# Optimization experiments

Hardware: AMD Instinct MI355X
Metric: run time of the kernel (lower is better)

Reference implementation:

```python
import math
import jax
import jax.numpy as jnp
from jax import lax
import numpy as np

D_MODEL = 2048
BATCH = 1
SEQ = 16384
DEPTH = 4

MEM_LEN = 256
EPS = 1e-6
DN_HEADS = 8
DN_DK = 128
DN_DV = 128
DN_CONV = 4
DN_CHUNK = 64
SWA_HEADS = 8
SWA_KV_HEADS = 2
SWA_DH = 64
WINDOW = 128
SB_HEADS = 4
SB_DH = 128
SB_BLOCK = 128
X_HEADS = 4
X_DH = 128
D_FF = 4096
FFN_CONV = 3
N_BRANCH = 3

DN_QK_WIDTH = DN_HEADS * DN_DK
DN_WIDTH = DN_HEADS * DN_DV
SWA_WIDTH = SWA_HEADS * SWA_DH
SWA_KV_WIDTH = SWA_KV_HEADS * SWA_DH
SB_WIDTH = SB_HEADS * SB_DH
X_WIDTH = X_HEADS * X_DH
IN_SIZES = (2 * DN_QK_WIDTH + DN_WIDTH, DN_WIDTH, DN_HEADS, DN_HEADS, SWA_WIDTH, 2 * SWA_KV_WIDTH, 3 * SB_WIDTH, N_BRANCH * D_MODEL)
IN_COLS = sum(IN_SIZES)


def rmsnorm(x, g):
    xf = x.astype(jnp.float32)
    y = xf * lax.rsqrt(jnp.mean(xf * xf, axis=-1, keepdims=True) + EPS)
    return (y * g.astype(jnp.float32)).astype(x.dtype)


def l2norm(x):
    xf = x.astype(jnp.float32)
    return xf * lax.rsqrt(jnp.sum(xf * xf, axis=-1, keepdims=True) + EPS)


def causal_dwconv(x, w):
    width = w.shape[0]
    seq = x.shape[1]
    xp = jnp.pad(x, ((0, 0), (width - 1, 0), (0, 0)))
    out = xp[:, 0:seq] * w[0]
    for i in range(1, width):
        out = out + xp[:, i:i + seq] * w[i]
    return out


def split_cols(t, sizes):
    offsets = [int(o) for o in np.cumsum(sizes)[:-1]]
    return jnp.split(t, offsets, axis=-1)


def alibi_slopes(n):
    return jnp.exp2(-8.0 * (jnp.arange(n, dtype=jnp.float32) + 1.0) / n)


def gated_delta_rule(q, k, v, g, beta):
    bsz, seq, heads, dk = q.shape
    dv = v.shape[-1]
    c = DN_CHUNK
    n = seq // c
    f32 = jnp.float32

    def chunks(t):
        return t.astype(f32).reshape(bsz, n, c, heads, -1).transpose(0, 1, 3, 2, 4)

    qc = chunks(q) * (dk ** -0.5)
    kc = chunks(k)
    vc = chunks(v)
    gc = jnp.cumsum(g.astype(f32).reshape(bsz, n, c, heads).transpose(0, 1, 3, 2), axis=-1)
    bc = beta.astype(f32).reshape(bsz, n, c, heads).transpose(0, 1, 3, 2)[..., None]
    causal = jnp.tril(jnp.ones((c, c), dtype=bool))
    strict = jnp.tril(jnp.ones((c, c), dtype=bool), -1)
    diff = gc[..., :, None] - gc[..., None, :]
    decay = jnp.where(causal, jnp.exp(jnp.where(causal, diff, 0.0)), 0.0)
    kb = kc * bc
    kk = jnp.einsum('bnhid,bnhjd->bnhij', kb, kc) * decay
    t_mat = jnp.eye(c, dtype=f32) + jnp.where(strict, kk, 0.0)
    u = lax.linalg.triangular_solve(t_mat, vc * bc, left_side=True, lower=True, unit_diagonal=True)
    w = lax.linalg.triangular_solve(t_mat, kb * jnp.exp(gc)[..., None], left_side=True, lower=True, unit_diagonal=True)
    qk = jnp.einsum('bnhid,bnhjd->bnhij', qc, kc) * decay
    q_dec = qc * jnp.exp(gc)[..., None]
    k_dec = kc * jnp.exp(gc[..., -1:] - gc)[..., None]
    g_last = jnp.exp(gc[..., -1])

    def step(state, xs):
        qk_n, qd_n, kd_n, u_n, w_n, gl_n = xs
        v_new = u_n - jnp.einsum('bhcd,bhde->bhce', w_n, state)
        o = jnp.einsum('bhcd,bhde->bhce', qd_n, state) + jnp.einsum('bhij,bhje->bhie', qk_n, v_new)
        state = state * gl_n[..., None, None] + jnp.einsum('bhcd,bhce->bhde', kd_n, v_new)
        return state, o

    xs = tuple(jnp.moveaxis(t, 1, 0) for t in (qk, q_dec, k_dec, u, w, g_last))
    state0 = jnp.zeros((bsz, heads, dk, dv), f32)
    _, o = lax.scan(step, state0, xs)
    return o.transpose(1, 0, 3, 2, 4).reshape(bsz, seq, heads, dv)


def sliding_window_gqa(q, k, v, sinks):
    bsz, seq = q.shape[:2]
    n = seq // WINDOW
    grp = SWA_HEADS // SWA_KV_HEADS
    qb = q.reshape(bsz, n, WINDOW, SWA_KV_HEADS, grp, SWA_DH)

    def band(t):
        tb = t.reshape(bsz, n, WINDOW, SWA_KV_HEADS, SWA_DH)
        prev = jnp.pad(tb, ((0, 0), (1, 0), (0, 0), (0, 0), (0, 0)))[:, :-1]
        return jnp.concatenate([prev, tb], axis=2)

    kb = band(k)
    vb = band(v)
    s = jnp.einsum('bnqhgd,bnkhd->bnhgqk', qb, kb).astype(jnp.float32) * (SWA_DH ** -0.5)
    qi = jnp.arange(WINDOW)[:, None]
    kj = jnp.arange(2 * WINDOW)[None, :]
    dist = qi + WINDOW - kj
    blk = jnp.arange(n)[:, None, None]
    valid = (dist >= 0) & (dist < WINDOW) & (blk * WINDOW + kj - WINDOW >= 0)
    slopes = alibi_slopes(SWA_HEADS).reshape(SWA_KV_HEADS, grp)[:, :, None, None]
    s = s - slopes * dist.astype(jnp.float32)
    s = jnp.where(valid[None, :, None, None], s, -jnp.inf)
    sink = sinks.astype(jnp.float32).reshape(SWA_KV_HEADS, grp)[:, :, None, None]
    m = jnp.maximum(jnp.max(s, axis=-1, keepdims=True), sink)
    p = jnp.exp(s - m)
    p = p / (jnp.sum(p, axis=-1, keepdims=True) + jnp.exp(sink - m))
    o = jnp.einsum('bnhgqk,bnkhd->bnqhgd', p.astype(vb.dtype), vb)
    return o.reshape(bsz, seq, SWA_WIDTH)


def stick_breaking_attention(q, k, v):
    bsz, seq, heads, dh = q.shape
    n = seq // SB_BLOCK
    f32 = jnp.float32
    tri_incl = jnp.tril(jnp.ones((SB_BLOCK, SB_BLOCK), f32))
    tri_blocks = jnp.tril(jnp.ones((n, n), f32), -1)
    scale = dh ** -0.5
    outs = []
    for i in range(n):
        nk = i + 1
        length = nk * SB_BLOCK
        q_blk = q[:, i * SB_BLOCK:(i + 1) * SB_BLOCK]
        k_blk = k[:, :length]
        v_blk = v[:, :length]
        z = jnp.einsum('bqhd,bshd->bhqs', q_blk, k_blk).astype(f32) * scale
        qpos = i * SB_BLOCK + jnp.arange(SB_BLOCK)
        valid = jnp.arange(length)[None, :] < qpos[:, None]
        zm = jnp.where(valid, z, -jnp.inf)
        l = jax.nn.log_sigmoid(-zm).reshape(bsz, heads, SB_BLOCK, nk, SB_BLOCK)
        rev_in = jnp.einsum('bhqnj,js->bhqns', l, tri_incl)
        after = jnp.einsum('bhqm,mn->bhqn', jnp.sum(l, axis=-1), tri_blocks[:nk, :nk])
        rev = (rev_in + after[..., None]).reshape(bsz, heads, SB_BLOCK, length)
        a = jnp.exp(zm + rev)
        outs.append(jnp.einsum('bhqs,bshd->bqhd', a.astype(v.dtype), v_blk))
    o = jnp.concatenate(outs, axis=1)
    return o.reshape(bsz, seq, heads * dh)


def hybrid_mixer(xn, w_in, dn_conv, dn_a_log, dn_dt_bias, dn_norm, swa_sinks, w_br_dn, w_br_swa, w_br_sb, w_o):
    bsz, seq, _ = xn.shape
    proj = xn @ w_in
    dn_qkv, dn_z, dn_a, dn_b, swa_q, swa_kv, sb_qkv, gates = split_cols(proj, IN_SIZES)
    dn_qkv = jax.nn.silu(causal_dwconv(dn_qkv, dn_conv))
    q, k, v = split_cols(dn_qkv, (DN_QK_WIDTH, DN_QK_WIDTH, DN_WIDTH))
    q = l2norm(q.reshape(bsz, seq, DN_HEADS, DN_DK))
    k = l2norm(k.reshape(bsz, seq, DN_HEADS, DN_DK))
    v = v.reshape(bsz, seq, DN_HEADS, DN_DV)
    g = -jnp.exp(dn_a_log.astype(jnp.float32)) * jax.nn.softplus(dn_a.astype(jnp.float32) + dn_dt_bias.astype(jnp.float32))
    beta = jax.nn.sigmoid(dn_b.astype(jnp.float32))
    o_dn = gated_delta_rule(q, k, v, g, beta)
    o_dn = rmsnorm(o_dn, dn_norm) * jax.nn.silu(dn_z.reshape(bsz, seq, DN_HEADS, DN_DV).astype(jnp.float32))
    y_dn = o_dn.reshape(bsz, seq, DN_WIDTH).astype(xn.dtype)
    swa_k, swa_v = split_cols(swa_kv, (SWA_KV_WIDTH, SWA_KV_WIDTH))
    y_swa = sliding_window_gqa(swa_q.reshape(bsz, seq, SWA_HEADS, SWA_DH), swa_k.reshape(bsz, seq, SWA_KV_HEADS, SWA_DH), swa_v.reshape(bsz, seq, SWA_KV_HEADS, SWA_DH), swa_sinks)
    sb_q, sb_k, sb_v = split_cols(sb_qkv, (SB_WIDTH, SB_WIDTH, SB_WIDTH))
    y_sb = stick_breaking_attention(sb_q.reshape(bsz, seq, SB_HEADS, SB_DH), sb_k.reshape(bsz, seq, SB_HEADS, SB_DH), sb_v.reshape(bsz, seq, SB_HEADS, SB_DH))
    gate = jax.nn.sigmoid(gates).reshape(bsz, seq, N_BRANCH, D_MODEL)
    merged = gate[:, :, 0] * (y_dn @ w_br_dn) + gate[:, :, 1] * (y_swa @ w_br_swa) + gate[:, :, 2] * (y_sb @ w_br_sb)
    return merged @ w_o


def memory_cross_attention(hn, mem_n, w_xq, w_xkv, w_xo):
    bsz, seq, _ = hn.shape
    q = (hn @ w_xq).reshape(bsz, seq, X_HEADS, X_DH)
    kv = (mem_n @ w_xkv).reshape(bsz, mem_n.shape[1], 2, X_HEADS, X_DH)
    s = jnp.einsum('bqhd,bmhd->bhqm', q, kv[:, :, 0]).astype(jnp.float32) * (X_DH ** -0.5)
    p = jax.nn.softmax(s, axis=-1)
    o = jnp.einsum('bhqm,bmhd->bqhd', p.astype(kv.dtype), kv[:, :, 1])
    return o.reshape(bsz, seq, X_WIDTH) @ w_xo


def conv_ffn(hn, w_up, ffn_conv, w_down):
    up = causal_dwconv(hn @ w_up, ffn_conv)
    gate, val = jnp.split(up, 2, axis=-1)
    return (jax.nn.silu(gate) * val) @ w_down


def setup_inputs(seed: int = 0) -> dict:
    key = jax.random.key(seed)
    ks = jax.random.split(key, 24)
    f32 = jnp.float32

    def dense(k, shape, fan_in):
        return jax.random.normal(k, shape, f32) * (fan_in ** -0.5)

    def gain(k, shape):
        return 1.0 + 0.02 * jax.random.normal(k, shape, f32)

    dt = jnp.exp(jax.random.uniform(ks[6], (DEPTH, DN_HEADS), f32, minval=math.log(1e-3), maxval=math.log(0.1)))
    return {
        'x': jax.random.normal(ks[0], (BATCH, SEQ, D_MODEL), f32),
        'mem': jax.random.normal(ks[1], (BATCH, MEM_LEN, D_MODEL), f32),
        'norm_mix': gain(ks[2], (DEPTH, D_MODEL)),
        'w_in': dense(ks[3], (DEPTH, D_MODEL, IN_COLS), D_MODEL),
        'dn_conv': dense(ks[4], (DEPTH, DN_CONV, 2 * DN_QK_WIDTH + DN_WIDTH), DN_CONV),
        'dn_a_log': jnp.log(jax.random.uniform(ks[5], (DEPTH, DN_HEADS), f32, minval=1.0, maxval=16.0)),
        'dn_dt_bias': dt + jnp.log(-jnp.expm1(-dt)),
        'dn_norm': gain(ks[7], (DEPTH, DN_DV)),
        'swa_sinks': 0.5 * jax.random.normal(ks[8], (DEPTH, SWA_HEADS), f32),
        'w_br_dn': dense(ks[9], (DEPTH, DN_WIDTH, D_MODEL), DN_WIDTH),
        'w_br_swa': dense(ks[10], (DEPTH, SWA_WIDTH, D_MODEL), SWA_WIDTH),
        'w_br_sb': dense(ks[11], (DEPTH, SB_WIDTH, D_MODEL), SB_WIDTH),
        'w_o': dense(ks[12], (DEPTH, D_MODEL, D_MODEL), D_MODEL),
        'norm_xattn': gain(ks[13], (DEPTH, D_MODEL)),
        'norm_mem': gain(ks[14], (DEPTH, D_MODEL)),
        'w_xq': dense(ks[15], (DEPTH, D_MODEL, X_WIDTH), D_MODEL),
        'w_xkv': dense(ks[16], (DEPTH, D_MODEL, 2 * X_WIDTH), D_MODEL),
        'w_xo': dense(ks[17], (DEPTH, X_WIDTH, D_MODEL), X_WIDTH),
        'norm_ffn': gain(ks[18], (DEPTH, D_MODEL)),
        'w_up': dense(ks[19], (DEPTH, D_MODEL, 2 * D_FF), D_MODEL),
        'ffn_conv': dense(ks[20], (DEPTH, FFN_CONV, 2 * D_FF), FFN_CONV),
        'w_down': dense(ks[21], (DEPTH, D_FF, D_MODEL), D_FF),
        'norm_final': gain(ks[22], (D_MODEL,)),
# ... rest of the reference not shown
```

## Files before the change

kernel.hip:

```cpp
#include <hip/hip_runtime.h>
#include <cstdio>
#include <cstdint>

#define GAS __attribute__((address_space(1)))
#define LAS __attribute__((address_space(3)))
typedef unsigned short bf16;
typedef unsigned u32x4 __attribute__((ext_vector_type(4)));
typedef unsigned u32x2 __attribute__((ext_vector_type(2)));
typedef float f32x4 __attribute__((ext_vector_type(4)));
typedef float f32x2 __attribute__((ext_vector_type(2)));
typedef short bf16x8 __attribute__((ext_vector_type(8)));

constexpr int S_ = 16384, D_ = 2048, DEPTH_ = 4, MEML = 256, DFF = 4096;
constexpr int NPROJ = 12800;
constexpr int PC_DNQ = 0, PC_DNK = 1024, PC_DNV = 2048, PC_A = 3072, PC_B = 3080, PC_SBK = 3328, PC_GATE = 3840, PC_Z = 9984,
              PC_SWAQ = 11008, PC_SWAK = 11520, PC_SWAV = 11648, PC_SBQ = 11776, PC_SBV = 12288;
constexpr int NPART_A = 4096, NPART_B = NPROJ - NPART_A;
constexpr int IN_COLS_SRC = 12560;
constexpr float EPS_ = 1e-6f;

constexpr size_t MiB = 1u << 20;
constexpr size_t WS_CTL = 0, CTL_ZERO_BYTES = 1 * MiB;
constexpr size_t WS_WIN = 2 * MiB;
constexpr size_t WS_WUP = 202 * MiB;
// ... 212 lines not shown

struct EpiMerge {
    static constexpr bool PERM = true, AFTER_DRAIN = false, HAS_MID = true;
    const unsigned char* gate; int ldg; bf16_t* mrgb; int ldc;
    __device__ __forceinline__ bool is_mid(int ktiles_done) const { return ktiles_done == 16 || ktiles_done == 24; }
    __device__ __forceinline__ void mid(f32x4 (&acc)[2][2][4][2], const Unit& u, int wr, int wc, int fr, int fq, int ktiles_done) const {
        const int row0 = launder_v(u.pm * BM + wr * 64 + fr), col0 = launder_v(u.pn * BM + wc * 64 + 8 * fq);
        const unsigned char* gnum = gate + (ktiles_done == 16 ? 0 : 2048); const unsigned char* gden = gnum + 2048;
#pragma unroll
        for (int ai = 0; ai < 2; ++ai)
#pragma unroll
          for (int mh = 0; mh < 2; ++mh) {
            u32x2 gn[2][2], gd[2][2];
#pragma unroll
            for (int m2 = 0; m2 < 2; ++m2)
#pragma unroll
                for (int bj = 0; bj < 2; ++bj) { const size_t off = (size_t)(row0 + ai * HALF + (2 * mh + m2) * 16) * ldg + col0 + bj * 32; gn[m2][bj] = *(const u32x2*)(gnum + off); gd[m2][bj] = *(const u32x2*)(gden + off); }
#pragma unroll
            for (int m2 = 0; m2 < 2; ++m2)
#pragma unroll
                for (int bj = 0; bj < 2; ++bj) { const u32x2 a = gn[m2][bj], b = gd[m2][bj]; const int m = 2 * mh + m2;
#define MRG_R(w_, sh_) ((float)(((a.w_) >> (sh_)) & 255u) * __builtin_amdgcn_rcpf((float)(((b.w_) >> (sh_)) & 255u)))
                    acc[ai][bj][m][0][0] *= MRG_R(x, 0); acc[ai][bj][m][0][1] *= MRG_R(x, 8); acc[ai][bj][m][0][2] *= MRG_R(x, 16); acc[ai][bj][m][0][3] *= MRG_R(x, 24);
                    acc[ai][bj][m][1][0] *= MRG_R(y, 0); acc[ai][bj][m][1][1] *= MRG_R(y, 8); acc[ai][bj][m][1][2] *= MRG_R(y, 16); acc[ai][bj][m][1][3] *= MRG_R(y, 24);
#undef MRG_R
                }
          }
    }
    __device__ __forceinline__ void operator()(const f32x4 (&acc)[2][2][4][2], const Unit& u, int wr, int wc, int fr, int fq) const {
        const int row0 = launder_v(u.pm * BM + wr * 64 + fr), col0 = launder_v(u.pn * BM + wc * 64 + 8 * fq);
        const unsigned char* g3 = gate + 4096;
#pragma unroll
        for (int ai = 0; ai < 2; ++ai) {
            u32x2 gw[4][2];
#pragma unroll
            for (int m = 0; m < 4; ++m)
#pragma unroll
                for (int bj = 0; bj < 2; ++bj) gw[m][bj] = *(const u32x2*)(g3 + (size_t)(row0 + ai * HALF + m * 16) * ldg + col0 + bj * 32);
#pragma unroll
            for (int m = 0; m < 4; ++m)
#pragma unroll
                for (int bj = 0; bj < 2; ++bj) { const size_t off = (size_t)(row0 + ai * HALF + m * 16) * ldc + col0 + bj * 32;
                    const u32x2 g2 = gw[m][bj]; const f32x4 a0 = acc[ai][bj][m][0], a1 = acc[ai][bj][m][1];
                    const float k255 = 1.f / 255.f;
                    float v[8];
                    v[0] = (float)(g2.x & 255u) * k255 * a0[0]; v[1] = (float)((g2.x >> 8) & 255u) * k255 * a0[1]; v[2] = (float)((g2.x >> 16) & 255u) * k255 * a0[2]; v[3] = (float)(g2.x >> 24) * k255 * a0[3];
                    v[4] = (float)(g2.y & 255u) * k255 * a1[0]; v[5] = (float)((g2.y >> 8) & 255u) * k255 * a1[1]; v[6] = (float)((g2.y >> 16) & 255u) * k255 * a1[2]; v[7] = (float)(g2.y >> 24) * k255 * a1[3];
                    u32x4 w; w.x = cvt_pk_bf16(v[0], v[1]); w.y = cvt_pk_bf16(v[2], v[3]); w.z = cvt_pk_bf16(v[4], v[5]); w.w = cvt_pk_bf16(v[6], v[7]);
                    *(u32x4*)(mrgb + off) = w; }
        }
    }
};

template <class Epi, class Sched, bool ALIGN_EPI = true>
__device__ __forceinline__ void gemm_phase(PG8_LAS unsigned char* lds, const Gemm g, const Sched& S, const Epi& E) {
    const int tid = launder_v(threadIdx.x), wid = __builtin_amdgcn_readfirstlane(tid >> 6), lane = tid & 63, wr = wid >> 2, wc = wid & 3, fr = lane & 15, fq = lane >> 4;
    const int K = g.K, nt = K / BK;
    unsigned voffA[2], voffB[2];
#pragma unroll
    for (int i = 0; i < 2; ++i) { int R, C; stage_rc(tid * 16 + i * 8192, R, C); const int Rb = 64 * (R >> 5) + perm32(R & 31);
        voffA[i] = (unsigned)(R * g.lda + C) * 2u; voffB[i] = (unsigned)(Rb * g.ldb + C) * 2u; }
    const size_t kstep = (size_t)(BK * 2);
    const size_t hstepA = (size_t)HALF * g.lda * 2, hstepB = (size_t)32 * g.ldb * 2;
    const size_t tstepA = 2 * hstepA, tstepB = (size_t)BM * g.ldb * 2;
    const unsigned ldsw = (unsigned)wid * 1024u;
    const int aoff = lds_byte(wr * 64 + fr, fq * 8), boff = lds_byte(wc * 32 + fr, fq * 8);
#define PG8_SA(b, h) (((b) * 2 + (h)) * HTB)
#define PG8_SB(b, h) ((4 + (b) * 2 + (h)) * HTB)
#define PG8_STAGE(bufoff, gbase, voff) do { _Pragma("unroll") for (int _i = 0; _i < 2; ++_i) \
        __builtin_amdgcn_global_load_lds((const unsigned*)((const char*)(gbase) + (voff)[_i]), (PG8_LAS unsigned*)(lds + (bufoff) + ldsw + _i * 8192), 16, 0, 0); } while (0)
#define PG8_LDA(dst, b, h) do { _Pragma("unroll") for (int m = 0; m < 4; ++m) _Pragma("unroll") for (int k = 0; k < 2; ++k) dst[m][k] = *(const PG8_LAS bf16x8*)(lds + PG8_SA(b, h) + aoff + m * 2048 + k * 1024); } while (0)
#define PG8_LDB(dst, b, h) do { _Pragma("unroll") for (int n = 0; n < 2; ++n) _Pragma("unroll") for (int k = 0; k < 2; ++k) dst[n][k] = *(const PG8_LAS bf16x8*)(lds + PG8_SB(b, h) + boff + n * 2048 + k * 1024); } while (0)
#define PG8_MMA(ai, bj, At, Bt) do { __builtin_amdgcn_s_setprio(1); _Pragma("unroll") for (int m = 0; m < 4; ++m) _Pragma("unroll") for (int n = 0; n < 2; ++n) _Pragma("unroll") for (int k = 0; k < 2; ++k) \
        acc[ai][bj][m][n] = __builtin_amdgcn_mfma_f32_16x16x32_bf16(Bt[n][k], At[m][k], acc[ai][bj][m][n], 0, 0, 0); __builtin_amdgcn_s_setprio(0); } while (0)
#define PG8_WAIT_V(n) asm volatile("s_waitcnt vmcnt(" #n ")" ::: "memory")
#define PG8_WAIT_L(n) asm volatile("s_waitcnt lgkmcnt(" #n ")" ::: "memory")
#define PG8_BAR __builtin_amdgcn_s_barrier()
#define PG8_SCHED __builtin_amdgcn_sched_barrier(0)
    Unit cur, nxt; int ui = 0;
    if (!S.next(0, cur)) return;
    f32x4 acc[2][2][4][2];
#pragma unroll
    for (int a = 0; a < 2; ++a)
#pragma unroll
        for (int b = 0; b < 2; ++b)
#pragma unroll
            for (int m = 0; m < 4; ++m)
#pragma unroll
                for (int n = 0; n < 2; ++n) acc[a][b][m][n] = (f32x4){0.f, 0.f, 0.f, 0.f};
    bf16x8 At[4][2], B0[2][2], B1[2][2];
    const char* cA = (const char*)g.A + (size_t)cur.pm * tstepA; const char* cB = (const char*)g.Bt + (size_t)cur.pn * tstepB;
    S.a_ready(cur);
    PG8_STAGE(PG8_SB(0, 0), cB, voffB); PG8_STAGE(PG8_SB(0, 1), cB + hstepB, voffB); PG8_STAGE(PG8_SA(0, 0), cA, voffA); PG8_STAGE(PG8_SA(0, 1), cA + hstepA, voffA);
    if (wr == 1) PG8_BAR;
    PG8_WAIT_V(2); PG8_BAR;
    PG8_STAGE(PG8_SB(1, 0), cB + kstep, voffB); PG8_STAGE(PG8_SA(1, 0), cA + kstep, voffA); PG8_STAGE(PG8_SB(1, 1), cB + hstepB + kstep, voffB);
    PG8_WAIT_V(6); PG8_BAR;
    for (;;) {
        const bool has_next = S.next(ui + 1, nxt);
        const char* nA = has_next ? (const char*)g.A + (size_t)nxt.pm * tstepA : cA; const char* nB = has_next ? (const char*)g.Bt + (size_t)nxt.pn * tstepB : cB;
        for (int t = 0; t < nt; t += 2) {
            const bool last = (t == nt - 2);
            const char* a1 = cA + (size_t)(t + 1) * kstep;
            const char* a2 = last ? nA : cA + (size_t)(t + 2) * kstep; const char* b2 = last ? nB : cB + (size_t)(t + 2) * kstep;
            const char* a3 = a2 + kstep; const char* b3 = b2 + kstep;
            if (last && has_next) S.a_ready(nxt);
// ... 54 lines not shown
__device__ __forceinline__ XcdBarrier xcd_barrier_post(unsigned* bar, volatile LAS unsigned* st) {
    XcdBarrier b; b.bar = bar; b.x = xb_xcc_id(); b.st = st; b.G = 0;
    if (threadIdx.x == 0) (void)xb_add(&bar[XB_XCNT(b.x)], 1u);
    return b;
}
__device__ __forceinline__ void xcd_barrier_complete(unsigned* bar, unsigned x, unsigned G, unsigned& nloc, unsigned& nx) {
    unsigned sum, cnt, mine, sp = 0u;
    for (;;) {
        sum = 0u; cnt = 0u; mine = 0u;
#pragma unroll
        for (unsigned j = 0; j < 16; ++j) { const unsigned c = xb_ld(&bar[XB_XCNT(j)]); sum += c; cnt += (c > 0u) ? 1u : 0u; mine = (j == x) ? c : mine; }
        if (sum == G) break;
        __builtin_amdgcn_s_sleep(1);
        if ((++sp & 255u) == 0u) { if (xb_ld(&bar[XB_TMO])) break; if (sp > XB_SPIN_CAP) { atomicAdd(&bar[XB_TMO], 1u); break; } }
    }
    nloc = mine > 0u ? mine : 1u; nx = cnt > 0u ? cnt : 1u;
}
__device__ __forceinline__ void xcd_barrier(const XcdBarrier& b) {
    asm volatile("s_waitcnt vmcnt(0)" ::: "memory");
    __syncthreads();
    if (threadIdx.x == 0) {
        unsigned* bar = b.bar;
        __builtin_amdgcn_s_waitcnt(0);
        unsigned nloc = b.st[0], nx = b.st[1];
        if (nloc == 0u) { xcd_barrier_complete(bar, b.x, b.G, nloc, nx); b.st[0] = nloc; b.st[1] = nx; }
        const unsigned old = xb_add(&bar[XB_XSUB(b.x)], 1u);
        const unsigned gen = old / nloc;
        if (old + 1u == (gen + 1u) * nloc) {
            __builtin_amdgcn_fence(__ATOMIC_RELEASE, "agent");
            asm volatile("s_waitcnt vmcnt(0)" ::: "memory");
            const unsigned og = xb_add(&bar[XB_TOP], 1u);
            const unsigned tg = og / nx;
            if (og + 1u == (tg + 1u) * nx) xb_add(&bar[XB_TOPGEN], 1u);
            else XB_SPIN(xb_ld(&bar[XB_TOPGEN]) == tg, bar);
            __builtin_amdgcn_fence(__ATOMIC_ACQUIRE, "agent");
            xb_add(&bar[XB_XGEN(b.x)], 1u);
            asm volatile("s_waitcnt vmcnt(0)" ::: "memory");
        } else {
            XB_SPIN(xb_ld(&bar[XB_XGEN(b.x)]) == gen, bar);
            __builtin_amdgcn_fence(__ATOMIC_ACQUIRE, "agent");
            asm volatile("s_waitcnt vmcnt(0)" ::: "memory");
        }
    }
    __syncthreads();
}

template <int MODE>
__device__ __forceinline__ void transpose_item(const float* __restrict__ W, int K, int Nsrc, bf16* __restrict__ WT, LAS float* scr, int kb, int nb, int lane, const float* __restrict__ gk, int ldw = 0  ) {
    const int k0 = 64 * kb, n0 = 32 * nb;
    const int dstc = n0 + (lane & 31);
    int srcc = dstc;
    if (MODE == 1) srcc = dstc < 3072 ? dstc : (dstc < 3088 ? dstc - 3072 + 4096 : (dstc < 3328 ? -1 : (dstc < 3840 ? dstc - 3328 + 5392 : (dstc < 9984 ? dstc - 3840 + 6416 : (dstc < 11008 ? dstc - 9984 + 3072 :
                          (dstc < 11520 ? dstc - 11008 + 4112 : (dstc < 11776 ? dstc - 11520 + 4624 : (dstc < 12288 ? dstc - 11776 + 4880 : dstc - 12288 + 5904))))))));
    const bool ok = srcc >= 0; const int sc = ok ? srcc : 0;
    const float* wp = W + (size_t)(k0 + (lane >> 5)) * Nsrc + sc;
    float v[32];
#pragma unroll
    for (int i = 0; i < 32; ++i) v[i] = wp[(size_t)(2 * i) * Nsrc];
    if (gk) { float gv[32];
#pragma unroll
        for (int i = 0; i < 32; ++i) gv[i] = gk[k0 + 2 * i + (lane >> 5)];
#pragma unroll
        for (int i = 0; i < 32; ++i) v[i] *= gv[i]; }
#pragma unroll
    for (int i = 0; i < 32; ++i) scr[(2 * i + (lane >> 5)) * 33 + (lane & 31)] = ok ? v[i] : 0.f;
    LDS_WAIT(); asm volatile("" ::: "memory");
    const int c = lane & 7;
#pragma unroll
    for (int j = 0; j < 4; ++j) { const int n = (lane >> 3) + 8 * j; const LAS float* s = scr + (8 * c) * 33 + n;
        u32x4 o; o.x = cvt_pk_bf16(s[0 * 33], s[1 * 33]); o.y = cvt_pk_bf16(s[2 * 33], s[3 * 33]); o.z = cvt_pk_bf16(s[4 * 33], s[5 * 33]); o.w = cvt_pk_bf16(s[6 * 33], s[7 * 33]);
        *(u32x4*)(WT + (size_t)(n0 + n) * (ldw ? ldw : K) + k0 + 8 * c) = o; }
    LDS_WAIT(); asm volatile("" ::: "memory");
}
__device__ __forceinline__ void rms_row_bf16(const float* xrow, const float* g, bf16* orow, int lane) {
    const f32x4* xr = (const f32x4*)xrow + lane; f32x4 v[8]; float s = 0.f;
#pragma unroll
    for (int j = 0; j < 8; ++j) { v[j] = xr[64 * j]; s += (v[j].x * v[j].x + v[j].y * v[j].y) + (v[j].z * v[j].z + v[j].w * v[j].w); }
    const float rstd = rsqrtf(wave_sum(s) * (1.f / D_) + EPS_);
    const f32x4* gr = (const f32x4*)g + lane;
    u32x2* o8 = (u32x2*)orow + lane;
    f32x4 gq[8];
#pragma unroll
    for (int j = 0; j < 8; ++j) gq[j] = gr[64 * j];
#pragma unroll
    for (int j = 0; j < 8; ++j) { const f32x4 gv = gq[j]; u32x2 w; w.x = cvt_pk_bf16(v[j].x * rstd * gv.x, v[j].y * rstd * gv.y); w.y = cvt_pk_bf16(v[j].z * rstd * gv.z, v[j].w * rstd * gv.w); o8[64 * j] = w; }
}
__device__ __forceinline__ void rms_row_f32_inplace(float* xrow, const float* g, int lane) {
    f32x4* xr = (f32x4*)xrow + lane; f32x4 v[8]; float s = 0.f;
#pragma unroll
    for (int j = 0; j < 8; ++j) { v[j] = xr[64 * j]; s += (v[j].x * v[j].x + v[j].y * v[j].y) + (v[j].z * v[j].z + v[j].w * v[j].w); }
    const float rstd = rsqrtf(wave_sum(s) * (1.f / D_) + EPS_);
    const f32x4* gr = (const f32x4*)g + lane;
#pragma unroll
    for (int j = 0; j < 8; ++j) { const f32x4 gv = gr[64 * j]; xr[64 * j] = v[j] * rstd * gv; }
}
__device__ __forceinline__ float red16(float v) { v += __shfl_xor(v, 1); v += __shfl_xor(v, 2); v += __shfl_xor(v, 4); v += __shfl_xor(v, 8); return v; }

typedef float f32x16 __attribute__((ext_vector_type(16)));
typedef __bf16 bf2v __attribute__((ext_vector_type(2)));
__device__ __forceinline__ unsigned pk2(float lo, float hi) { const f32x2 v = {lo, hi}; return __builtin_bit_cast(unsigned, __builtin_convertvector(v, bf2v)); }
#define MFMA16(a, b, c) __builtin_amdgcn_mfma_f32_16x16x32_bf16((a), (b), (c), 0, 0, 0)
#define MFMA32(a, b, c) __builtin_amdgcn_mfma_f32_32x32x16_bf16((a), (b), (c), 0, 0, 0)
constexpr int DU_NKW = 0, DU_QP = 32768, DU_BM = 49152, DU_OP = 81920, DU_BYTES = 98304;
constexpr int P_K = 0, P_Q = 17408, P_VBT = 52736, P_KBGT = 71168, P_KDT = 89600, P_TINV = 108032, P_QK = 117248, P_T11T = 126464, P_M1T = 129024, P_SM = 131584, P_CW = 132096, P_PS = 138240, P_QD = 142336, P_AB = 159744;
constexpr int LDK = 136, LDT = 72, LDL = 68, LDS40 = 40;
__device__ __forceinline__ bf16x8 ldfrag(const LAS bf16* mat, int ld, int row0, int k0, int fr, int fq) { return *(const LAS bf16x8*)(mat + (row0 + fr) * ld + k0 + 8 * fq); }
// ... 637 lines not shown
        }
#pragma unroll
        for (int r = 0; r < 8; ++r) *(u32x4*)(act + (size_t)(t0 + 8 * bt + r) * 4096 + c) = ov[r];
        gp0 = gr[8]; vp0 = vr[8]; gp1 = gr[9]; vp1 = vr[9];
    }
}

__device__ __forceinline__ const void* arg_ptr(int i) {
    const int off = launder_s(i * 8);
    const __attribute__((address_space(4))) char* ka = (const __attribute__((address_space(4))) char*)__builtin_amdgcn_kernarg_segment_ptr();
    return *(const void* const __attribute__((address_space(4)))*)(ka + off);
}
#define AIN(i) ((const float*)arg_ptr(i))
struct Args { const float* in[23]; float* out; unsigned char* ws; };
static_assert(sizeof(Args) == 25 * 8, "Args has no padding");

__global__ void __launch_bounds__(NWAVES * 64, 2) fwd_kernel(Args args) {
    extern __shared__ __attribute__((aligned(16))) unsigned char lds_raw[];
    LAS unsigned char* lds = (LAS unsigned char*)lds_raw;
    const int tid0 = threadIdx.x;
    const int G = gridDim.x, bx = blockIdx.x;
    const int NGW = G * NWAVES;
    unsigned* ctl0 = (unsigned*)((unsigned char*)arg_ptr(24) + WS_CTL);
    for (int u = tid0; u < (LDS_BYTES - LDSCTL_OFF) / 4; u += NWAVES * 64) ((LAS unsigned*)(lds + LDSCTL_OFF))[u] = 0u;
    __syncthreads();
    volatile LAS unsigned* MISC = (volatile LAS unsigned*)(lds + MISC_OFF);
    (void)xcd_barrier_post(ctl0 + CW_BAR, MISC + 8);
    if (bx >= 8) (void)xcd_barrier_post(ctl0 + CW_BAR2, MISC + 10);
#define GRID_BAR() do { XcdBarrier b_; b_.bar = (unsigned*)((unsigned char*)arg_ptr(24) + WS_CTL) + CW_BAR; b_.x = xb_xcc_id(); b_.st = MISC + 8; b_.G = gridDim.x; xcd_barrier(b_); } while (0)
#define SUB_BAR() do { XcdBarrier b_; b_.bar = (unsigned*)((unsigned char*)arg_ptr(24) + WS_CTL) + CW_BAR2; b_.x = xb_xcc_id(); b_.st = MISC + 10; b_.G = gridDim.x - 8; xcd_barrier(b_); } while (0)
#define PHASE_IDS() const int tid = launder_v(threadIdx.x), lane = tid & 63, wave = __builtin_amdgcn_readfirstlane(tid >> 6), gw = bx * NWAVES + wave; (void)lane; (void)gw; (void)tid; WS_PTRS()

#define WS_PTRS() unsigned char* ws = (unsigned char*)arg_ptr(24); float* hbuf = (float*)arg_ptr(23); (void)hbuf; \
    bf16* Win_t = (bf16*)(ws + WS_WIN); bf16* Wup_t = (bf16*)(ws + WS_WUP); bf16* Wdn_t = (bf16*)(ws + WS_WDN); bf16* Wo_t = (bf16*)(ws + WS_WO); \
    bf16* Wbd_t = (bf16*)(ws + WS_WBD); bf16* Wbs_t = (bf16*)(ws + WS_WBS); bf16* Wbb_t = (bf16*)(ws + WS_WBB); \
    bf16* Wxq_t = (bf16*)(ws + WS_WXQ); bf16* Wxkv_t = (bf16*)(ws + WS_WXKV); bf16* Wxo_t = (bf16*)(ws + WS_WXO); \
    bf16* XN = (bf16*)(ws + WS_XN); bf16* PROJ = (bf16*)(ws + WS_PROJ); bf16* UP = (bf16*)(ws + WS_UP); bf16* ACT = (bf16*)(ws + WS_ACT); \
    unsigned char* DPREP = ws + WS_DPREP; bf16* ORAW = (bf16*)(ws + WS_ORAW); bf16* OPB = (bf16*)(ws + WS_OPB); (void)OPB; bf16* Y = (bf16*)(ws + WS_Y); \
    unsigned char* GATES = ws + WS_MRG; (void)GATES; bf16* MRGB = (bf16*)(ws + WS_MRGB); bf16* XQ = (bf16*)(ws + WS_XQ); bf16* XO = (bf16*)(ws + WS_XO); \
    bf16* KV = (bf16*)(ws + WS_KV); bf16* MEMN = (bf16*)(ws + WS_MEMN); float* GL = (float*)(ws + WS_GL); unsigned* ctl = (unsigned*)(ws + WS_CTL); unsigned long long* SSQ = (unsigned long long*)(ws + WS_SSQ); (void)SSQ; \
    (void)Win_t; (void)Wup_t; (void)Wdn_t; (void)Wo_t; (void)Wbd_t; (void)Wbs_t; (void)Wbb_t; (void)Wxq_t; (void)Wxkv_t; (void)Wxo_t; (void)XN; (void)PROJ; (void)UP; (void)ACT; \
    (void)DPREP; (void)ORAW; (void)Y; (void)MRGB; (void)XQ; (void)XO; (void)KV; (void)MEMN; (void)GL; (void)ctl

#define CONVERT_WEIGHTS(LIN, LREST, W0_, NW_) do { \
        LAS float* scr = (LAS float*)(lds + wave * 16384); \
        constexpr int N_IN = 32 * 400, N_UP = 32 * 256, N_DN = 64 * 64, N_O = 32 * 64, N_BD = 16 * 64, N_BS = 8 * 64, N_XQ = 32 * 16, N_XKV = 32 * 32, N_XO = 8 * 64; \
        constexpr int N_REST = N_UP + N_DN + N_O + N_BD + 2 * N_BS + N_XQ + N_XKV + N_XO; \
        const int lin_ = (LIN), lrest_ = (LREST); \
        const int nitems_ = (lin_ >= 0 ? N_IN : 0) + (lrest_ >= 0 ? N_REST : 0); \
        _Pragma("unroll 1") for (int it = (W0_); it < nitems_; it += (NW_)) { \
            int r = it; \
            if (lin_ >= 0) { if (r < N_IN) { const int kb = r / 400, nb = r % 400; \
                transpose_item<1>(AIN(3) + (size_t)lin_ * 2048 * IN_COLS_SRC, 2048, IN_COLS_SRC, Win_t + (size_t)lin_ * NPROJ * 2048, scr, kb, nb, lane, AIN(2) + lin_ * 2048); continue; } r -= N_IN; } \
            TR_CASE(N_UP, 19, 2048, 8192, Wup_t, AIN(18) + lrest_ * 2048) TR_CASE(N_DN, 21, 4096, 2048, Wdn_t, nullptr) TR_CASE(N_O, 12, 2048, 2048, Wo_t, nullptr) TR_CASEW(N_BD, 9, 1024, 2048, 0) \
            TR_CASEW(N_BS, 10, 512, 2048, 1024) TR_CASEW(N_BS, 11, 512, 2048, 1536) TR_CASE(N_XQ, 15, 2048, 512, Wxq_t, AIN(13) + lrest_ * 2048) TR_CASE(N_XKV, 16, 2048, 1024, Wxkv_t, nullptr) TR_CASE(N_XO, 17, 512, 2048, Wxo_t, nullptr) \
        } } while (0)
#define TR_CASEW(NPER, IDX, KK, NN, KOFF) \
            if (r < (NPER)) { const int kb = r / ((NN) / 32), nb = r % ((NN) / 32); \
                transpose_item<0>(AIN(IDX) + (size_t)lrest_ * (KK) * (NN), KK, NN, Wbd_t + (size_t)lrest_ * 2048 * 2048 + (KOFF), scr, kb, nb, lane, nullptr, 2048); continue; } r -= (NPER);
#define TR_CASE(NPER, IDX, KK, NN, DSTP, GK) \
            if (r < (NPER)) { const int kb = r / ((NN) / 32), nb = r % ((NN) / 32); \
                transpose_item<0>(AIN(IDX) + (size_t)lrest_ * (KK) * (NN), KK, NN, (DSTP) + (size_t)lrest_ * (NN) * (KK), scr, kb, nb, lane, GK); continue; } r -= (NPER);
    {
        PHASE_IDS();
        CONVERT_WEIGHTS(0, -1, gw, NGW);
#pragma unroll 1
        for (int m = gw; m < S_; m += NGW) {
            const f32x4* xr = (const f32x4*)(AIN(0) + (size_t)m * D_) + lane; u32x2* o8 = (u32x2*)(XN + (size_t)m * D_) + lane; float ss = 0.f;
            f32x4 xv[8];
#pragma unroll
            for (int j = 0; j < 8; ++j) xv[j] = xr[64 * j];
#pragma unroll
            for (int j = 0; j < 8; ++j) { const f32x4 v = xv[j]; ss += (v.x * v.x + v.y * v.y) + (v.z * v.z + v.w * v.w); u32x2 w; w.x = cvt_pk_bf16(v.x, v.y); w.y = cvt_pk_bf16(v.z, v.w); o8[64 * j] = w; }
            ss = wave_sum(ss); if (lane == 0) SSQ[m] = (unsigned long long)(ss * 1048576.f); }
#pragma unroll 1
        for (int it = gw; it < 4 * MEML; it += NGW) { const int l = it / MEML, m = it % MEML;
            rms_row_bf16(AIN(1) + (size_t)m * D_, AIN(14) + l * D_, MEMN + ((size_t)l * MEML + m) * D_, lane); }
    }
    GRID_BAR();

#pragma unroll 1
    for (int l = 0; l < DEPTH_; ++l) {

        { WS_PTRS(); pg8::Gemm g{XN, Win_t + (size_t)l * NPROJ * D_, S_, NPART_A, D_, D_, D_}; pg8::StaticOrder SO; SO.init(S_, NPART_A, G, bx);
          pg8::EpiProj E{PROJ, NPROJ, SSQ + (size_t)(3 * l) * S_, GATES, PC_GATE, NPART_A};
          pg8::gemm_phase<pg8::EpiProj, pg8::StaticOrder, true>(lds, g, SO, E); }
        GRID_BAR();
        { PHASE_IDS(); float kmax = 0.f;
#pragma unroll 1
          for (int t = gw; t < S_; t += NGW) { const u32x4 r = *(const u32x4*)(PROJ + (size_t)t * NPROJ + PC_SBK + 8 * lane); float ss = dot8(r, r); ss = red16(ss); kmax = fmaxf(kmax, ss); }
          if ((lane & 15) == 0) atomicMax(ctl + CW_KMAX + l * 64 + (lane >> 4), __float_as_uint(kmax));
          const float* convw = AIN(4) + (size_t)l * 4 * 3072; const float* alog = AIN(5) + l * 8; const float* dtb = AIN(6) + l * 8;
          int cur_hd = -1;
          const unsigned char* zero16 = (const unsigned char*)(ctl + CW_ZERO16);
          float alog_c = 0.f, dtb_c = 0.f;
          if (bx < (S_ / 64) * 8) { const int u0 = bx, hd0 = u0 & 7, t00 = (u0 >> 3) * 64;
              __syncthreads();
              prep_stage_raw(lds, PROJ, zero16, t00, hd0, tid);
              asm volatile("s_waitcnt vmcnt(0)" ::: "memory"); }
#pragma unroll 1
          for (int u = bx; u < (S_ / 64) * 8; u += G) { const int hd = u & 7;
            if (hd != cur_hd) {
                __syncthreads();
                for (int i = tid; i < 4 * 384; i += NWAVES * 64) { const int tap = i / 384, c = i % 384; ((LAS float*)(lds + P_CW))[i] = convw[tap * 3072 + (c >> 7) * 1024 + hd * 128 + (c & 127)]; }
                alog_c = alog[hd]; dtb_c = dtb[hd];
                asm volatile("" : "+v"(alog_c), "+v"(dtb_c));
                cur_hd = hd; }
            delta_prep_unit(lds, PROJ, convw, alog_c, dtb_c, DPREP + ((size_t)hd * (S_ / 64) + (u >> 3)) * DU_BYTES, GL + u, OPB, (u >> 3) * 64, hd, tid, zero16, (u + G < (S_ / 64) * 8) ? ((u + G) >> 3) * 64 : -1); }
          __syncthreads(); }
        GRID_BAR();
        { PHASE_IDS();
        if (bx < 8) delta_scan_head(lds, DPREP, GL, ORAW, bx, tid);
// ... 13 lines not shown
            if (tid == 0) { unsigned* bar0 = ctl + CW_BAR; XB_SPIN(xb_ld(ctl + CW_B1CNT + l * 64) < (unsigned)(G - 8), bar0); __builtin_amdgcn_fence(__ATOMIC_ACQUIRE, "agent"); asm volatile("s_waitcnt vmcnt(0)" ::: "memory"); }
            __syncthreads();
            {
              const int j = bx - 8, NSH = G - 8;
              const float* sinks = AIN(8) + l * 8;
              int u0, u1, u2;
              if (NSH == 248) {
                  const bool shortg = (j >= 184 && j < 192) || j >= 200;
                  if (shortg) { const int si = j < 192 ? j - 184 : 8 + (j - 200); u0 = 2 * si; u1 = 2 * si + 1; u2 = 256 + si; }
                  else { const int li = j < 184 ? j : j - 8;
                      if (li < 144) { u0 = 112 + li; u1 = 256 + 56 + li; u2 = -1; }
                      else { const int k2 = li - 144; u0 = 256 + 200 + k2; u1 = k2 < 8 ? 256 + 248 + k2 : -1; u2 = -1; } } }
              else { u0 = j; u1 = j + NSH; u2 = j + 2 * NSH; if (u1 >= 512) u1 = -1; if (u2 >= 512) u2 = -1; }
#pragma unroll 1
              for (int k = 0; k < 3; ++k) { const int u = (k == 0) ? u0 : (k == 1 ? u1 : u2);
                  if (u < 0) continue;
                  if (u < 256) sb_unit(lds, PROJ, __uint_as_float(ctl[CW_KMAX + l * 64 + (u & 3)]), Y, u & 3, u >> 2, tid);
                  else swa_unit(lds, PROJ, sinks, Y, (u - 256) & 1, (u - 256) >> 1, tid); }
            }
            __syncthreads();
            if (!late) { CONVERT_WEIGHTS(-1, l, gw - 8 * NWAVES, NGW - 8 * NWAVES); }
        } }
        GRID_BAR();
        { PHASE_IDS();
#pragma unroll 1
          for (int t = gw; t < S_; t += 2 * NGW) { dpost_token(ORAW, OPB, PROJ, AIN(7) + l * 128, Y, t, lane); dpost_token(ORAW, OPB, PROJ, AIN(7) + l * 128, Y, t + NGW, lane); } }
        GRID_BAR();
        { WS_PTRS(); pg8::StaticOrder SO; SO.init(S_, D_, G, bx);
          pg8::Gemm g{Y, Wbd_t + (size_t)l * 2048 * 2048, S_, D_, 2048, 2048, 2048}; pg8::EpiMerge E{GATES, 6144, MRGB, D_};
          pg8::gemm_phase<pg8::EpiMerge, pg8::StaticOrder, true>(lds, g, SO, E); }
        GRID_BAR();
        { WS_PTRS(); pg8::Gemm g{MRGB, Wo_t + (size_t)l * D_ * D_, S_, D_, D_, D_, D_}; pg8::StaticOrder SO; SO.init(S_, D_, G, bx);
          pg8::EpiRes E{XN, D_, SSQ + (size_t)(3 * l + 1) * S_};
          pg8::gemm_phase<pg8::EpiRes, pg8::StaticOrder, true>(lds, g, SO, E); }
        GRID_BAR();
        { WS_PTRS(); pg8::Gemm g{XN, Wxq_t + (size_t)l * 512 * D_, S_, 512, D_, D_, D_}; pg8::StaticOrder SO; SO.init(S_, 512, G, bx);
          pg8::EpiBf16 E{XQ, 512, SSQ + (size_t)(3 * l + 1) * S_};
          pg8::gemm_phase<pg8::EpiBf16, pg8::StaticOrder, true>(lds, g, SO, E); }
        { WS_PTRS(); pg8::Gemm g{MEMN + (size_t)l * MEML * D_, Wxkv_t + (size_t)l * 1024 * D_, MEML, 1024, D_, D_, D_}; pg8::StaticOrder SO; SO.init(MEML, 1024, G, (bx + G - 128) % G);
          pg8::EpiBf16 E{KV + (size_t)l * MEML * 1024, 1024, nullptr};
          pg8::gemm_phase<pg8::EpiBf16, pg8::StaticOrder, true>(lds, g, SO, E); }
        { PHASE_IDS(); if (bx >= 132 && l + 1 < DEPTH_) { CONVERT_WEIGHTS(l + 1, -1, gw - 132 * NWAVES, NGW - 132 * NWAVES); } }
        GRID_BAR();
        { PHASE_IDS();
#pragma unroll 1
          for (int u = bx; u < 256; u += G) xattn_unit(lds, XQ, KV + (size_t)l * MEML * 1024, XO, u & 3, u >> 2, tid);
          __syncthreads(); }
        GRID_BAR();
        { WS_PTRS(); pg8::Gemm g{XO, Wxo_t + (size_t)l * D_ * 512, S_, D_, 512, 512, 512}; pg8::StaticOrder SO; SO.init(S_, D_, G, bx);
          pg8::EpiRes E{XN, D_, SSQ + (size_t)(3 * l + 2) * S_};
          pg8::gemm_phase<pg8::EpiRes, pg8::StaticOrder, true>(lds, g, SO, E); }
        GRID_BAR();
        { WS_PTRS(); pg8::Gemm g{XN, Wup_t + (size_t)l * 8192 * D_, S_, 8192, D_, D_, D_}; pg8::StaticOrder SO; SO.init(S_, 8192, G, bx);
          pg8::EpiBf16 E{UP, 8192, SSQ + (size_t)(3 * l + 2) * S_};
          pg8::gemm_phase<pg8::EpiBf16, pg8::StaticOrder, true>(lds, g, SO, E); }
        GRID_BAR();
        { PHASE_IDS();
#pragma unroll 1
          for (int it = gw; it < (S_ / 32) * 8; it += NGW) convact_item(UP, AIN(20) + (size_t)l * 3 * 8192, ACT, it >> 3, it & 7, lane); }
        GRID_BAR();
        { WS_PTRS(); pg8::Gemm g{ACT, Wdn_t + (size_t)l * D_ * DFF, S_, D_, DFF, DFF, DFF}; pg8::StaticOrder SO; SO.init(S_, D_, G, bx);
          pg8::EpiRes E{XN, D_, SSQ + (size_t)(3 * l + 3) * S_};
          pg8::gemm_phase<pg8::EpiRes, pg8::StaticOrder, true>(lds, g, SO, E); }
        GRID_BAR();
    }
    { PHASE_IDS();
#pragma unroll 1
      for (int m = gw; m < S_; m += NGW) { const u32x2* hr = (const u32x2*)(XN + (size_t)m * D_) + lane; f32x4* orow = (f32x4*)(hbuf + (size_t)m * D_) + lane; const f32x4* gr = (const f32x4*)AIN(22) + lane;
          const float rstd = rsqrtf((float)SSQ[(size_t)(3 * DEPTH_) * S_ + m] * (1.f / (2048.f * 1048576.f)) + EPS_);
          u32x2 hv[8]; f32x4 gq[8];
#pragma unroll
          for (int j = 0; j < 8; ++j) { hv[j] = hr[64 * j]; gq[j] = gr[64 * j]; }
#pragma unroll
          for (int j = 0; j < 8; ++j) { const f32x4 v = {bf_lo(hv[j].x), bf_hi(hv[j].x), bf_lo(hv[j].y), bf_hi(hv[j].y)}; orow[64 * j] = v * rstd * gq[j]; } } }
}

extern "C" void kernel_launch(void* const* d_in, const int* in_sizes, int n_in, void* d_out, int out_size, void* d_ws, size_t ws_size, hipStream_t stream) {
    static int grid = 0;
    if (grid == 0) {
        if (n_in != 23 || out_size != S_ * D_ || ws_size < WS_END) { fprintf(stderr, "kernel_launch: unexpected shapes (n_in %d, out %d, ws %zu, need %zu)\n", n_in, out_size, ws_size, (size_t)WS_END); grid = -1; return; }
        int dev = 0, cus = 0, per_cu = 0;
        if (hipGetDevice(&dev) != hipSuccess || hipDeviceGetAttribute(&cus, hipDeviceAttributeMultiprocessorCount, dev) != hipSuccess) { grid = -1; return; }
        if (hipFuncSetAttribute((const void*)fwd_kernel, hipFuncAttributeMaxDynamicSharedMemorySize, LDS_BYTES) != hipSuccess) { fprintf(stderr, "kernel_launch: hipFuncSetAttribute failed\n"); grid = -1; return; }
        if (hipOccupancyMaxActiveBlocksPerMultiprocessor(&per_cu, (const void*)fwd_kernel, NWAVES * 64, LDS_BYTES) != hipSuccess || per_cu < 1)
            fprintf(stderr, "kernel_launch: occupancy query reports %d workgroups per CU\n", per_cu);
        (void)hipGetLastError();
        grid = cus;
    }
    if (grid < 0) return;
    if (hipMemsetAsync((char*)d_ws + WS_CTL, 0, CTL_ZERO_BYTES, stream) != hipSuccess || hipMemsetAsync((char*)d_ws + WS_SSQ, 0, SSQ_BYTES, stream) != hipSuccess) { fprintf(stderr, "kernel_launch: memset failed\n"); return; }
    Args a{};
    for (int i = 0; i < 23; ++i) a.in[i] = (const float*)d_in[i];
    a.out = (float*)d_out; a.ws = (unsigned char*)d_ws;
    hipLaunchKernelGGL(fwd_kernel, dim3(grid), dim3(NWAVES * 64), LDS_BYTES, stream, a);
    const hipError_t le = hipPeekAtLastError();
    if (le != hipSuccess) fprintf(stderr, "kernel_launch: launch failed: %s\n", hipGetErrorName(le));
}
```

Measured before the change: 9.397 ms.

## Fuse FFN causal conv and SwiGLU activation into up-projection GEMM epilogue

The up-projection GEMM epilogue now applies the 3-tap causal depthwise conv and the gated SiLU product directly on the accumulator tile. Row shifts use DPP lane moves, and the combined activation is written straight to ACT instead of first writing the full 8192-wide UP tensor. The W_up columns are permuted at weight conversion so each lane holds matching gate and value channels. Rows at tile boundaries are saved to a small halo buffer, and a lightweight fixup pass recomputes only those rows afterward. The aim is to remove the large UP write and re-read; the cost is a heavier epilogue with more register pressure and an extra small phase.

```diff
diff --git a/kernel.hip b/kernel.hip
--- a/kernel.hip
+++ b/kernel.hip
@@ -288,6 +288,88 @@
     }
 };
 
+struct EpiConv {
+    static constexpr bool PERM = true, AFTER_DRAIN = false, HAS_MID = false;
+    bf16_t* act; const unsigned long long* ssq; const float* cw  ; bf16_t* halo  ;
+    __device__ __forceinline__ void operator()(const f32x4 (&acc)[2][2][4][2], const Unit& u, int wr, int wc, int fr, int fq) const {
+        const int row0 = launder_v(u.pm * BM + wr * 64 + fr), chb = launder_v(u.pn * 128 + wc * 32 + 8 * fq);
+        float rs[2][4];
+        { unsigned long long q[2][4];
+#pragma unroll
+            for (int ai = 0; ai < 2; ++ai)
+#pragma unroll
+                for (int m = 0; m < 4; ++m) q[ai][m] = ssq[row0 + ai * HALF + m * 16];
+#pragma unroll
+            for (int ai = 0; ai < 2; ++ai)
+#pragma unroll
+                for (int m = 0; m < 4; ++m) rs[ai][m] = rsqrtf((float)q[ai][m] * (1.f / (2048.f * 1048576.f)) + 1e-6f); }
+        unsigned PK[2][4][2][4];
+#pragma unroll
+        for (int ai = 0; ai < 2; ++ai)
+#pragma unroll
+            for (int m = 0; m < 4; ++m)
+#pragma unroll
+                for (int bj = 0; bj < 2; ++bj) { const f32x4 v0 = acc[ai][bj][m][0] * rs[ai][m], v1 = acc[ai][bj][m][1] * rs[ai][m];
+                    PK[ai][m][bj][0] = cvt_pk_bf16(v0[0], v0[1]); PK[ai][m][bj][1] = cvt_pk_bf16(v0[2], v0[3]); PK[ai][m][bj][2] = cvt_pk_bf16(v1[0], v1[1]); PK[ai][m][bj][3] = cvt_pk_bf16(v1[2], v1[3]); }
+#pragma unroll
+        for (int ai = 0; ai < 2; ++ai)
+#pragma unroll
+            for (int m = 0; m < 4; ++m)
+#pragma unroll
+                for (int bj = 0; bj < 2; ++bj)
+#pragma unroll
+                    for (int k = 0; k < 4; ++k) asm volatile("" : "+v"(PK[ai][m][bj][k]));
+        float wg[3][8], wv[3][8];
+#pragma unroll
+        for (int i = 0; i < 3; ++i) { const f32x4 a = *(const f32x4*)(cw + i * 8192 + chb), b = *(const f32x4*)(cw + i * 8192 + chb + 4), c = *(const f32x4*)(cw + i * 8192 + 4096 + chb), d = *(const f32x4*)(cw + i * 8192 + 4096 + chb + 4);
+            wg[i][0] = a[0]; wg[i][1] = a[1]; wg[i][2] = a[2]; wg[i][3] = a[3]; wg[i][4] = b[0]; wg[i][5] = b[1]; wg[i][6] = b[2]; wg[i][7] = b[3];
+            wv[i][0] = c[0]; wv[i][1] = c[1]; wv[i][2] = c[2]; wv[i][3] = c[3]; wv[i][4] = d[0]; wv[i][5] = d[1]; wv[i][6] = d[2]; wv[i][7] = d[3]; }
+#pragma unroll
+        for (int ai = 0; ai < 2; ++ai) {
+            const int grp = u.pm * 4 + ai * 2 + wr;
+            unsigned r1p[2][4], r2p[2][4];
+#pragma unroll
+            for (int bj = 0; bj < 2; ++bj)
+#pragma unroll
+                for (int k = 0; k < 4; ++k) { r1p[bj][k] = 0u; r2p[bj][k] = 0u; }
+#pragma unroll
+            for (int m = 0; m < 4; ++m) {
+                unsigned P[2][4], x1[2][4], x2[2][4];
+#pragma unroll
+                for (int bj = 0; bj < 2; ++bj)
+#pragma unroll
+                    for (int k = 0; k < 4; ++k) P[bj][k] = PK[ai][m][bj][k];
+#pragma unroll
+                for (int bj = 0; bj < 2; ++bj)
+#pragma unroll
+                    for (int k = 0; k < 4; ++k) {
+                        const unsigned r1 = (unsigned)__builtin_amdgcn_update_dpp(0, (int)P[bj][k], 0x121, 0xf, 0xf, false);
+                        const unsigned r2 = (unsigned)__builtin_amdgcn_update_dpp(0, (int)P[bj][k], 0x122, 0xf, 0xf, false);
+                        x1[bj][k] = (fr >= 1) ? r1 : r1p[bj][k]; x2[bj][k] = (fr >= 2) ? r2 : r2p[bj][k];
+                        r1p[bj][k] = r1; r2p[bj][k] = r2; }
+                const int row = row0 + ai * HALF + m * 16;
+                const bool first2 = (m == 0) && (fr < 2);
+                if (first2 || ((m == 3) && (fr >= 14))) {
+                    const int slot = first2 ? 2 + fr : fr - 14;
+                    bf16_t* hp = halo + ((size_t)(grp * 4 + slot) * 2) * 4096 + chb;
+                    u32x4 w0 = {P[0][0], P[0][1], P[0][2], P[0][3]}, w1 = {P[1][0], P[1][1], P[1][2], P[1][3]};
+                    *(u32x4*)hp = w0; *(u32x4*)(hp + 4096) = w1; }
+                if (!first2) {
+                    unsigned o[4];
+#pragma unroll
+                    for (int k = 0; k < 4; ++k) {
+                        const float g0 = wg[0][2 * k] * bf_lo(x2[0][k]) + wg[1][2 * k] * bf_lo(x1[0][k]) + wg[2][2 * k] * bf_lo(P[0][k]);
+                        const float g1 = wg[0][2 * k + 1] * bf_hi(x2[0][k]) + wg[1][2 * k + 1] * bf_hi(x1[0][k]) + wg[2][2 * k + 1] * bf_hi(P[0][k]);
+                        const float v0 = wv[0][2 * k] * bf_lo(x2[1][k]) + wv[1][2 * k] * bf_lo(x1[1][k]) + wv[2][2 * k] * bf_lo(P[1][k]);
+                        const float v1 = wv[0][2 * k + 1] * bf_hi(x2[1][k]) + wv[1][2 * k + 1] * bf_hi(x1[1][k]) + wv[2][2 * k + 1] * bf_hi(P[1][k]);
+                        o[k] = cvt_pk_bf16(g0 * __builtin_amdgcn_rcpf(1.f + __expf(-g0)) * v0, g1 * __builtin_amdgcn_rcpf(1.f + __expf(-g1)) * v1); }
+                    u32x4 w = {o[0], o[1], o[2], o[3]};
+                    *(u32x4*)(act + (size_t)row * 4096 + chb) = w; }
+            }
+        }
+    }
+};
+
 template <class Epi, class Sched, bool ALIGN_EPI = true>
 __device__ __forceinline__ void gemm_phase(PG8_LAS unsigned char* lds, const Gemm g, const Sched& S, const Epi& E) {
     const int tid = launder_v(threadIdx.x), wid = __builtin_amdgcn_readfirstlane(tid >> 6), lane = tid & 63, wr = wid >> 2, wc = wid & 3, fr = lane & 15, fq = lane >> 4;
@@ -448,6 +530,7 @@
     int srcc = dstc;
     if (MODE == 1) srcc = dstc < 3072 ? dstc : (dstc < 3088 ? dstc - 3072 + 4096 : (dstc < 3328 ? -1 : (dstc < 3840 ? dstc - 3328 + 5392 : (dstc < 9984 ? dstc - 3840 + 6416 : (dstc < 11008 ? dstc - 9984 + 3072 :
                           (dstc < 11520 ? dstc - 11008 + 4112 : (dstc < 11776 ? dstc - 11520 + 4624 : (dstc < 12288 ? dstc - 11776 + 4880 : dstc - 12288 + 5904))))))));
+    if (MODE == 2) srcc = ((dstc >> 5) & 1) * 4096 + (dstc >> 8) * 128 + ((dstc >> 6) & 3) * 32 + (dstc & 31);
     const bool ok = srcc >= 0; const int sc = ok ? srcc : 0;
     const float* wp = W + (size_t)(k0 + (lane >> 5)) * Nsrc + sc;
     float v[32];
@@ -1191,12 +1274,15 @@
             int r = it; \
             if (lin_ >= 0) { if (r < N_IN) { const int kb = r / 400, nb = r % 400; \
                 transpose_item<1>(AIN(3) + (size_t)lin_ * 2048 * IN_COLS_SRC, 2048, IN_COLS_SRC, Win_t + (size_t)lin_ * NPROJ * 2048, scr, kb, nb, lane, AIN(2) + lin_ * 2048); continue; } r -= N_IN; } \
-            TR_CASE(N_UP, 19, 2048, 8192, Wup_t, AIN(18) + lrest_ * 2048) TR_CASE(N_DN, 21, 4096, 2048, Wdn_t, nullptr) TR_CASE(N_O, 12, 2048, 2048, Wo_t, nullptr) TR_CASEW(N_BD, 9, 1024, 2048, 0) \
+            TR_CASE2(N_UP, 19, 2048, 8192, Wup_t, AIN(18) + lrest_ * 2048) TR_CASE(N_DN, 21, 4096, 2048, Wdn_t, nullptr) TR_CASE(N_O, 12, 2048, 2048, Wo_t, nullptr) TR_CASEW(N_BD, 9, 1024, 2048, 0) \
             TR_CASEW(N_BS, 10, 512, 2048, 1024) TR_CASEW(N_BS, 11, 512, 2048, 1536) TR_CASE(N_XQ, 15, 2048, 512, Wxq_t, AIN(13) + lrest_ * 2048) TR_CASE(N_XKV, 16, 2048, 1024, Wxkv_t, nullptr) TR_CASE(N_XO, 17, 512, 2048, Wxo_t, nullptr) \
         } } while (0)
 #define TR_CASEW(NPER, IDX, KK, NN, KOFF) \
             if (r < (NPER)) { const int kb = r / ((NN) / 32), nb = r % ((NN) / 32); \
                 transpose_item<0>(AIN(IDX) + (size_t)lrest_ * (KK) * (NN), KK, NN, Wbd_t + (size_t)lrest_ * 2048 * 2048 + (KOFF), scr, kb, nb, lane, nullptr, 2048); continue; } r -= (NPER);
+#define TR_CASE2(NPER, IDX, KK, NN, DSTP, GK) \
+            if (r < (NPER)) { const int kb = r / ((NN) / 32), nb = r % ((NN) / 32); \
+                transpose_item<2>(AIN(IDX) + (size_t)lrest_ * (KK) * (NN), KK, NN, (DSTP) + (size_t)lrest_ * (NN) * (KK), scr, kb, nb, lane, GK); continue; } r -= (NPER);
 #define TR_CASE(NPER, IDX, KK, NN, DSTP, GK) \
             if (r < (NPER)) { const int kb = r / ((NN) / 32), nb = r % ((NN) / 32); \
                 transpose_item<0>(AIN(IDX) + (size_t)lrest_ * (KK) * (NN), KK, NN, (DSTP) + (size_t)lrest_ * (NN) * (KK), scr, kb, nb, lane, GK); continue; } r -= (NPER);
@@ -1316,12 +1402,33 @@
           pg8::gemm_phase<pg8::EpiRes, pg8::StaticOrder, true>(lds, g, SO, E); }
         GRID_BAR();
         { WS_PTRS(); pg8::Gemm g{XN, Wup_t + (size_t)l * 8192 * D_, S_, 8192, D_, D_, D_}; pg8::StaticOrder SO; SO.init(S_, 8192, G, bx);
-          pg8::EpiBf16 E{UP, 8192, SSQ + (size_t)(3 * l + 2) * S_};
-          pg8::gemm_phase<pg8::EpiBf16, pg8::StaticOrder, true>(lds, g, SO, E); }
+          pg8::EpiConv E{ACT, SSQ + (size_t)(3 * l + 2) * S_, AIN(20) + (size_t)l * 3 * 8192, UP};
+          pg8::gemm_phase<pg8::EpiConv, pg8::StaticOrder, true>(lds, g, SO, E); }
         GRID_BAR();
-        { PHASE_IDS();
-#pragma unroll 1
-          for (int it = gw; it < (S_ / 32) * 8; it += NGW) convact_item(UP, AIN(20) + (size_t)l * 3 * 8192, ACT, it >> 3, it & 7, lane); }
+        { PHASE_IDS(); const float* cw = AIN(20) + (size_t)l * 3 * 8192;
+#pragma unroll 1
+          for (int it = bx * NWAVES * 64 + tid; it < 512 * 512; it += G * NWAVES * 64) {
+              const int c = (it & 511) * 8, rj = it >> 9, grp = rj >> 1, j = rj & 1, t = 64 * grp + j;
+              const bf16* h0 = UP + ((size_t)(grp * 4 + 2 + j) * 2) * 4096 + c;
+              const bf16* h1 = j ? UP + ((size_t)(grp * 4 + 2) * 2) * 4096 + c : UP + ((size_t)((grp - 1) * 4 + 1) * 2) * 4096 + c;
+              const bf16* h2 = j ? UP + ((size_t)((grp - 1) * 4 + 1) * 2) * 4096 + c : UP + ((size_t)((grp - 1) * 4 + 0) * 2) * 4096 + c;
+              const u32x4 z4 = {0u, 0u, 0u, 0u};
+              const bool p1 = j || grp > 0, p2 = grp > 0;
+              const u32x4 g0 = *(const u32x4*)h0, v0 = *(const u32x4*)(h0 + 4096);
+              const u32x4 g1 = p1 ? *(const u32x4*)h1 : z4, v1 = p1 ? *(const u32x4*)(h1 + 4096) : z4;
+              const u32x4 g2 = p2 ? *(const u32x4*)h2 : z4, v2 = p2 ? *(const u32x4*)(h2 + 4096) : z4;
+              float ga[8], va[8];
+#define FX_TAP(i, G_, V_, OP) { const f32x4 a = *(const f32x4*)(cw + (i) * 8192 + c), b = *(const f32x4*)(cw + (i) * 8192 + c + 4), d = *(const f32x4*)(cw + (i) * 8192 + 4096 + c), e = *(const f32x4*)(cw + (i) * 8192 + 4096 + c + 4); \
+              ga[0] OP a[0] * bf_lo(G_.x); ga[1] OP a[1] * bf_hi(G_.x); ga[2] OP a[2] * bf_lo(G_.y); ga[3] OP a[3] * bf_hi(G_.y); ga[4] OP b[0] * bf_lo(G_.z); ga[5] OP b[1] * bf_hi(G_.z); ga[6] OP b[2] * bf_lo(G_.w); ga[7] OP b[3] * bf_hi(G_.w); \
+              va[0] OP d[0] * bf_lo(V_.x); va[1] OP d[1] * bf_hi(V_.x); va[2] OP d[2] * bf_lo(V_.y); va[3] OP d[3] * bf_hi(V_.y); va[4] OP e[0] * bf_lo(V_.z); va[5] OP e[1] * bf_hi(V_.z); va[6] OP e[2] * bf_lo(V_.w); va[7] OP e[3] * bf_hi(V_.w); }
+              FX_TAP(0, g2, v2, =) FX_TAP(1, g1, v1, +=) FX_TAP(2, g0, v0, +=)
+#undef FX_TAP
+              u32x4 o;
+#define FX_ACT(x_, y_) ((x_) * __builtin_amdgcn_rcpf(1.f + __expf(-(x_))) * (y_))
+              o.x = cvt_pk_bf16(FX_ACT(ga[0], va[0]), FX_ACT(ga[1], va[1])); o.y = cvt_pk_bf16(FX_ACT(ga[2], va[2]), FX_ACT(ga[3], va[3]));
+              o.z = cvt_pk_bf16(FX_ACT(ga[4], va[4]), FX_ACT(ga[5], va[5])); o.w = cvt_pk_bf16(FX_ACT(ga[6], va[6]), FX_ACT(ga[7], va[7]));
+#undef FX_ACT
+              *(u32x4*)(ACT + (size_t)t * 4096 + c) = o; } }
         GRID_BAR();
         { WS_PTRS(); pg8::Gemm g{ACT, Wdn_t + (size_t)l * D_ * DFF, S_, D_, DFF, DFF, DFF}; pg8::StaticOrder SO; SO.init(S_, D_, G, bx);
           pg8::EpiRes E{XN, D_, SSQ + (size_t)(3 * l + 3) * S_};
```

Measured after the change: 9.052 ms. 1.04x faster.
